# Performance work log

Hardware: AMD Instinct MI355X
Metric: run time of the kernel (lower is better)

## Reference

```python
import math
import jax, jax.numpy as jnp
from jax import lax

D_MODEL = 1024
BATCH = 4
SEQ = 4096
DEPTH = 4

EPS = 1e-6
N_BRANCH = 4
Q_BLOCK = 128

A_PATTERNS = ((128, 1), (512, 4), (2048, 16))
A_GROUPS = len(A_PATTERNS)
A_SLOTS = 6
A_HEAD_DIM = 64
A_HEADS = A_GROUPS * A_SLOTS
A_QKV = A_HEADS * A_HEAD_DIM
A_WIDTH = A_SLOTS * A_HEAD_DIM

B_WIDTH = 384
B_BLOCKS = 6
B_BLOCK_DIM = B_WIDTH // B_BLOCKS
B_CONV = 4
B_CONV_LEFT = 1
B_C = 8.0

C_HEADS = 4
C_HALF = 64
C_VDIM = 2 * C_HALF
C_QK = C_HEADS * 2 * C_HALF
C_WIDTH = C_HEADS * C_VDIM

D_HEADS = 6
D_NOPE = 64
D_ROPE = 32
D_VDIM = 64
D_QLR = 256
D_KVLR = 128
D_WIDTH = D_HEADS * D_VDIM
ROPE_BASE = 10000.0

IN_SPLITS = (
    ("a_q", A_QKV), ("a_k", A_QKV), ("a_v", A_QKV), ("a_g", A_WIDTH),
    ("b_x", B_WIDTH), ("b_g", B_WIDTH),
    ("c_q", C_QK), ("c_k", C_QK), ("c_v", C_WIDTH), ("c_g", C_WIDTH),
    ("d_cq", D_QLR), ("d_ckv", D_KVLR), ("d_kr", D_ROPE), ("d_g", D_WIDTH),
    ("gate", N_BRANCH * D_MODEL),
)
IN_WIDTH = sum(size for _, size in IN_SPLITS)


def rmsnorm(x, g):
    xf = x.astype(jnp.float32)
    y = xf * lax.rsqrt(jnp.mean(xf * xf, axis=-1, keepdims=True) + EPS)
    return (y * g.astype(jnp.float32)).astype(x.dtype)


def alibi_slopes(n):
    return jnp.asarray([2.0 ** (-8.0 * (i + 1) / n) for i in range(n)], dtype=jnp.float32)


def rope_tables(s):
    inv = ROPE_BASE ** (-jnp.arange(0, D_ROPE, 2, dtype=jnp.float32) / D_ROPE)
    ang = jnp.arange(s, dtype=jnp.float32)[:, None] * inv[None, :]
    return jnp.cos(ang), jnp.sin(ang)


def apply_rope(x, cos, sin):
    x1, x2 = jnp.split(x, 2, axis=-1)
    return jnp.concatenate([x1 * cos - x2 * sin, x1 * sin + x2 * cos], axis=-1)


def split_in(p):
    out, off = {}, 0
    for name, size in IN_SPLITS:
        out[name] = p[..., off:off + size]
        off += size
    return out


def dilated_window_attention(q, k, v, window, dilation, slopes):
    b, s, h, dh = q.shape
    n = window // (2 * dilation)
    L = s // dilation
    nb = -(-L // n)
    Lp = nb * n

    def to_sub(t):
        t = t.reshape(b, L, dilation, h, dh).transpose(0, 2, 3, 1, 4)
        return jnp.pad(t, ((0, 0), (0, 0), (0, 0), (0, Lp - L), (0, 0)))

    def neighbourhood(t):
        t = jnp.pad(to_sub(t), ((0, 0), (0, 0), (0, 0), (n, n), (0, 0)))
        t = t.reshape(b, dilation, h, nb + 2, n, dh)
        return jnp.concatenate([t[:, :, :, :-2], t[:, :, :, 1:-1], t[:, :, :, 2:]], axis=4)

    qs = to_sub(q).reshape(b, dilation, h, nb, n, dh)
    ks, vs = neighbourhood(k), neighbourhood(v)
    qi = jnp.arange(nb)[:, None] * n + jnp.arange(n)[None, :]
    ki = jnp.arange(nb)[:, None] * n - n + jnp.arange(3 * n)[None, :]
    rel = jnp.abs(ki[:, None, :] - qi[:, :, None])
    valid = (rel <= n) & (ki[:, None, :] >= 0) & (ki[:, None, :] < L)
    dist = (rel * dilation).astype(jnp.float32)
    sc = jnp.einsum("brhnqd,brhnkd->brhnqk", qs, ks) * (dh ** -0.5)
    sc = sc - slopes[:, None, None, None] * dist
    sc = jnp.where(valid, sc, -jnp.inf)
    lse = jax.nn.logsumexp(sc, axis=-1)
    o = jnp.einsum("brhnqk,brhnkd->brhnqd", jnp.exp(sc - lse[..., None]), vs)
    o = o.reshape(b, dilation, h, Lp, dh)[:, :, :, :L].transpose(0, 3, 1, 2, 4).reshape(b, s, h, dh)
    lse = lse.reshape(b, dilation, h, Lp)[..., :L].transpose(0, 3, 1, 2).reshape(b, s, h)
    return o, lse


def mixer_a(q, k, v):
    b, s, _ = q.shape
    shp = (b, s, A_GROUPS, A_SLOTS, A_HEAD_DIM)
    q, k, v = q.reshape(shp), k.reshape(shp), v.reshape(shp)
    slopes = alibi_slopes(A_SLOTS)
    outs, lses = [], []
    for g, (window, dilation) in enumerate(A_PATTERNS):
        o, l = dilated_window_attention(q[:, :, g], k[:, :, g], v[:, :, g], window, dilation, slopes)
        outs.append(o)
        lses.append(l)
    wts = jax.nn.softmax(jnp.stack(lses, axis=2), axis=2)
    o = jnp.einsum("bsgh,bsghd->bshd", wts, jnp.stack(outs, axis=2))
    return o.reshape(b, s, A_WIDTH)


def rglru_scan(xc, w_r, b_r, w_i, b_i, lam, reverse):
    b, s, w = xc.shape
    xb = xc.reshape(b, s, B_BLOCKS, B_BLOCK_DIM)
    r = jax.nn.sigmoid(jnp.einsum("bsnc,ncd->bsnd", xb, w_r).reshape(b, s, w) + b_r)
    i = jax.nn.sigmoid(jnp.einsum("bsnc,ncd->bsnd", xb, w_i).reshape(b, s, w) + b_i)
    log_a = -B_C * r * jax.nn.softplus(-lam.astype(jnp.float32))
    a = jnp.exp(log_a)
    u = jnp.sqrt(-jnp.expm1(2.0 * log_a)) * (i * xc)

    def combine(e1, e2):
        a1, u1 = e1
        a2, u2 = e2
        return a1 * a2, a2 * u1 + u2

    _, hseq = lax.associative_scan(combine, (a, u), reverse=reverse, axis=1)
    return hseq


def mixer_b(xb, conv_w, conv_b, w_r, b_r, w_i, b_i, lam):
    s = xb.shape[1]
    xp = jnp.pad(xb, ((0, 0), (B_CONV_LEFT, B_CONV - 1 - B_CONV_LEFT), (0, 0)))
    xc = conv_b + sum(xp[:, j:j + s] * conv_w[j] for j in range(B_CONV))
    h_fwd = rglru_scan(xc, w_r[0], b_r[0], w_i[0], b_i[0], lam[0], reverse=False)
    h_bwd = rglru_scan(xc, w_r[1], b_r[1], w_i[1], b_i[1], lam[1], reverse=True)
    return h_fwd + h_bwd


def mixer_c(q, k, v, lam_q1, lam_k1, lam_q2, lam_k2, subln, layer):
    b, s, _ = q.shape
    nq = s // Q_BLOCK
    q = q.reshape(b, nq, Q_BLOCK, C_HEADS, 2, C_HALF).transpose(1, 0, 2, 3, 4, 5)
    k = k.reshape(b, s, C_HEADS, 2, C_HALF)
    v = v.reshape(b, s, C_HEADS, C_VDIM)
    lam_init = 0.8 - 0.6 * math.exp(-0.3 * layer)
    lam = jnp.exp(jnp.sum(lam_q1 * lam_k1)) - jnp.exp(jnp.sum(lam_q2 * lam_k2)) + lam_init
    slopes = alibi_slopes(C_HEADS)
    pos = jnp.arange(s, dtype=jnp.float32)
    qpos = pos.reshape(nq, Q_BLOCK)

    def block(args):
        qb, qp = args
        sc = jnp.einsum("bqhcd,bkhcd->bhcqk", qb, k) * (C_HALF ** -0.5)
        sc = sc - slopes[None, :, None, None, None] * jnp.abs(qp[:, None] - pos[None, :])
        p = jax.nn.softmax(sc, axis=-1)
        return jnp.einsum("bhqk,bkhd->bqhd", p[:, :, 0] - lam * p[:, :, 1], v)

    o = lax.map(block, (q, qpos))
    o = o.transpose(1, 0, 2, 3, 4).reshape(b, s, C_HEADS, C_VDIM)
    o = rmsnorm(o, subln) * (1.0 - lam_init)
    return o.reshape(b, s, C_WIDTH)


def mixer_d(c_q, c_kv, k_rope, q_norm, kv_norm, w_uq, w_ukv, cos, sin):
    b, s, _ = c_q.shape
    nq = s // Q_BLOCK
    q = jnp.einsum("bsr,re->bse", rmsnorm(c_q, q_norm), w_uq).reshape(b, s, D_HEADS, D_NOPE + D_ROPE)
    kv = jnp.einsum("bsr,re->bse", rmsnorm(c_kv, kv_norm), w_ukv).reshape(b, s, D_HEADS, D_NOPE + D_VDIM)
    q_rope = apply_rope(q[..., D_NOPE:], cos[None, :, None], sin[None, :, None])
    k_nope, v = kv[..., :D_NOPE], kv[..., D_NOPE:]
    k_rope = apply_rope(k_rope, cos[None], sin[None])
    scale = (D_NOPE + D_ROPE) ** -0.5
    qn = q[..., :D_NOPE].reshape(b, nq, Q_BLOCK, D_HEADS, D_NOPE).transpose(1, 0, 2, 3, 4)
    qr = q_rope.reshape(b, nq, Q_BLOCK, D_HEADS, D_ROPE).transpose(1, 0, 2, 3, 4)

    def block(args):
        qnb, qrb = args
        sc = (jnp.einsum("bqhd,bkhd->bhqk", qnb, k_nope)
              + jnp.einsum("bqhr,bkr->bhqk", qrb, k_rope)) * scale
        p = jax.nn.softmax(sc, axis=-1)
        return jnp.einsum("bhqk,bkhd->bqhd", p, v)

    o = lax.map(block, (qn, qr))
    return o.transpose(1, 0, 2, 3, 4).reshape(b, s, D_WIDTH)


def setup_inputs(seed: int = 0) -> dict:
    key = jax.random.key(seed)
    ks = jax.random.split(key, 28)
    f32 = jnp.float32

    def nrm(k, shape, scale):
        return jax.random.normal(k, shape, f32) * scale

    def gain(k, shape):
        return 1.0 + 0.02 * jax.random.normal(k, shape, f32)

    a0 = jax.random.uniform(ks[11], (DEPTH, 2, B_WIDTH), f32, 0.9, 0.999)
    return {
        "x": nrm(ks[0], (BATCH, SEQ, D_MODEL), 1.0),
        "norm_pre": gain(ks[1], (DEPTH, D_MODEL)),
        "norm_post": gain(ks[2], (DEPTH, D_MODEL)),
        "w_in": nrm(ks[3], (DEPTH, D_MODEL, IN_WIDTH), D_MODEL ** -0.5),
        "conv_w": nrm(ks[4], (DEPTH, B_CONV, B_WIDTH), B_CONV ** -0.5),
        "conv_b": nrm(ks[5], (DEPTH, B_WIDTH), 0.01),
        "lru_wr": nrm(ks[6], (DEPTH, 2, B_BLOCKS, B_BLOCK_DIM, B_BLOCK_DIM), B_BLOCK_DIM ** -0.5),
        "lru_br": nrm(ks[7], (DEPTH, 2, B_WIDTH), 0.01),
        "lru_wi": nrm(ks[8], (DEPTH, 2, B_BLOCKS, B_BLOCK_DIM, B_BLOCK_DIM), B_BLOCK_DIM ** -0.5),
        "lru_bi": nrm(ks[9], (DEPTH, 2, B_WIDTH), 0.01),
        "lru_lambda": jnp.log(a0) - jnp.log1p(-a0),
        "diff_lam_q1": nrm(ks[12], (DEPTH, C_HALF), 0.1),
        "diff_lam_k1": nrm(ks[13], (DEPTH, C_HALF), 0.1),
        "diff_lam_q2": nrm(ks[14], (DEPTH, C_HALF), 0.1),
        "diff_lam_k2": nrm(ks[15], (DEPTH, C_HALF), 0.1),
        "diff_subln": gain(ks[16], (DEPTH, C_VDIM)),
        "mla_q_norm": gain(ks[17], (DEPTH, D_QLR)),
        "mla_kv_norm": gain(ks[18], (DEPTH, D_KVLR)),
        "mla_w_uq": nrm(ks[19], (DEPTH, D_QLR, D_HEADS * (D_NOPE + D_ROPE)), D_QLR ** -0.5),
        "mla_w_ukv": nrm(ks[20], (DEPTH, D_KVLR, D_HEADS * (D_NOPE + D_VDIM)), D_KVLR ** -0.5),
        "w_br_a": nrm(ks[21], (DEPTH, A_WIDTH, D_MODEL), A_WIDTH ** -0.5),
        "w_br_b": nrm(ks[22], (DEPTH, B_WIDTH, D_MODEL), B_WIDTH ** -0.5),
        "w_br_c": nrm(ks[23], (DEPTH, C_WIDTH, D_MODEL), C_WIDTH ** -0.5),
        "w_br_d": nrm(ks[24], (DEPTH, D_WIDTH, D_MODEL), D_WIDTH ** -0.5),
        "b_gate": nrm(ks[25], (DEPTH, N_BRANCH, D_MODEL), 0.01),
        "w_out": nrm(ks[26], (DEPTH, D_MODEL, D_MODEL), D_MODEL ** -0.5),
    }


def reference(x, norm_pre, norm_post, w_in, conv_w, conv_b, lru_wr, lru_br, lru_wi, lru_bi,
              lru_lambda, diff_lam_q1, diff_lam_k1, diff_lam_q2, diff_lam_k2, diff_subln,
              mla_q_norm, mla_kv_norm, mla_w_uq, mla_w_ukv, w_br_a, w_br_b, w_br_c, w_br_d,
              b_gate, w_out):
    b, s, _ = x.shape
    cos, sin = rope_tables(s)
    for l in range(DEPTH):
        h = rmsnorm(x, norm_pre[l])
        p = split_in(jnp.einsum("bsd,de->bse", h, w_in[l], preferred_element_type=jnp.float32))
        y_a = mixer_a(p["a_q"], p["a_k"], p["a_v"]) * jax.nn.silu(p["a_g"])
# ... rest of the reference not shown
```

## Files before the change

### kernel.hip

```cpp
#include <hip/hip_runtime.h>
#include <hip/hip_cooperative_groups.h>
#include <cstdio>
#include <cmath>
namespace cg = cooperative_groups;

#ifndef IM
#define IM 127
#endif
#ifndef ONE_LAUNCH
#define ONE_LAUNCH 1
#endif

typedef unsigned short u16;
typedef short bf16x8 __attribute__((ext_vector_type(8)));
typedef short s16x4 __attribute__((ext_vector_type(4)));
typedef float f32x4 __attribute__((ext_vector_type(4)));
typedef float f32x16 __attribute__((ext_vector_type(16)));
typedef unsigned u32x4 __attribute__((ext_vector_type(4)));
#define DI __device__ __forceinline__
#define LDSP(T, p) ((__attribute__((address_space(3))) T*)(p))

constexpr int NTOK = 16384, SEQ = 4096, DM = 1024, INW = 11552, DEPTH = 4;
constexpr int C_AQ = 0, C_AK = 1152, C_AV = 2304, C_AG = 3456, C_BX = 3840, C_BG = 4224, C_CQ = 4608, C_CK = 5120,
              C_CV = 5632, C_CG = 6144, C_DCQ = 6656, C_DCKV = 6912, C_DKR = 7040, C_DG = 7072, C_GATE = 7456;
// ... 36 lines not shown
constexpr size_t OFF_Y = OFF_SU + SZ_SA;
constexpr size_t SZ_Y = (size_t)NTOK * YW * 2;
constexpr size_t WS_NEED = OFF_Y + SZ_Y;

struct Params {
  const float *x, *norm_pre, *norm_post, *w_in, *conv_w, *conv_b, *lru_wr, *lru_br, *lru_wi, *lru_bi, *lru_lambda,
      *lq1, *lk1, *lq2, *lk2, *subln, *qnorm, *kvnorm, *w_uq, *w_ukv, *w_br_a, *w_br_b, *w_br_c, *w_br_d, *b_gate, *w_out;
  float* out;
  char* ws;
  double inv[16];
  int phase_lo, phase_hi;
};

__shared__ __attribute__((aligned(1024))) char shm[147456];

DI u16 f2bf(float x) { __bf16 b = (__bf16)x; return __builtin_bit_cast(u16, b); }
DI float bf2f(u16 b) { return __uint_as_float(((unsigned)b) << 16); }
DI unsigned pack2(float a, float b) { return (unsigned)f2bf(a) | ((unsigned)f2bf(b) << 16); }
DI float sigmoidf_(float v) { return 1.f / (1.f + __expf(-v)); }
DI float siluf_(float v) { return v / (1.f + __expf(-v)); }
#define MFMA32(a, b, c) __builtin_amdgcn_mfma_f32_32x32x16_bf16((a), (b), (c), 0, 0, 0)
#define MFMA16(a, b, c) __builtin_amdgcn_mfma_f32_16x16x32_bf16((a), (b), (c), 0, 0, 0)
DI int otid() { int t = threadIdx.x; asm volatile("" : "+v"(t)); return t; }
DI int crow(int reg, int h) { return (reg & 3) + 8 * (reg >> 2) + 4 * h; }

DI int next_item(unsigned* ctr) {
  int* s = (int*)(shm + 147456 - 16);
  __syncthreads();
  if (threadIdx.x == 0) *s = (int)atomicAdd(ctr, 1u);
  __syncthreads();
  return *s;
}

DI void transpose_job(const float* __restrict__ src, int K, int N, u16* __restrict__ dst, int ldd, int koff,
                      const float* __restrict__ kscale, float cmul) {
  float(*tile)[65] = (float(*)[65])shm;
  const int ntn = (N + 63) / 64, ntk = K / 64, nt = ntn * ntk, tid = threadIdx.x;
  for (int t = blockIdx.x; t < nt; t += gridDim.x) {
    const int tk = t % ntk, tn = t / ntk, k0 = tk * 64, n0 = tn * 64;
#pragma unroll
    for (int i = 0; i < 8; ++i) {
      const int k = (tid >> 6) + 8 * i, n = n0 + (tid & 63);
      float v = (n < N) ? src[(size_t)(k0 + k) * N + n] : 0.f;
      if (kscale) v *= kscale[k0 + k];
      tile[k][tid & 63] = v * cmul;
    }
    __syncthreads();
    {
      const int n = tid >> 3, kc = (tid & 7) * 8;
      if (n0 + n < N) {
        uint4 o;
        o.x = pack2(tile[kc + 0][n], tile[kc + 1][n]);
// ... 10 lines not shown
DI void phase_prologue(const Params& P) {
  char* ws = P.ws;
  for (int l = 0; l < DEPTH; ++l) {
    transpose_job(P.w_in + (size_t)l * DM * INW, DM, INW, (u16*)(ws + OFF_WINT) + (size_t)l * 11776 * 1024, 1024, 0, nullptr, 1.f);
    transpose_job(P.w_uq + (size_t)l * 256 * 576, 256, 576, (u16*)(ws + OFF_WUQT) + (size_t)l * 768 * 256, 256, 0,
                  P.qnorm + l * 256, 0.10206207261596575f * LOG2E  );
    transpose_job(P.w_ukv + (size_t)l * 128 * 768, 128, 768, (u16*)(ws + OFF_WUKVT) + (size_t)l * 768 * 128, 128, 0,
                  P.kvnorm + l * 128, 1.f);
    u16* wbr = (u16*)(ws + OFF_WBRT) + (size_t)l * 1024 * YW;
    transpose_job(P.w_br_a + (size_t)l * 384 * DM, 384, DM, wbr, YW, Y_A, nullptr, 1.f);
    transpose_job(P.w_br_b + (size_t)l * 384 * DM, 384, DM, wbr, YW, Y_B, nullptr, 1.f);
    transpose_job(P.w_br_c + (size_t)l * 512 * DM, 512, DM, wbr, YW, Y_C, nullptr, 1.f);
    transpose_job(P.w_br_d + (size_t)l * 384 * DM, 384, DM, wbr, YW, Y_D, nullptr, 1.f);
    transpose_job(P.w_out + (size_t)l * DM * DM, DM, DM, (u16*)(ws + OFF_WOUTT) + (size_t)l * DM * DM, DM, 0, nullptr, 1.f);
  }
  const int gtid = blockIdx.x * 512 + threadIdx.x, gn = gridDim.x * 512;
  u16* lruT = (u16*)(ws + OFF_LRUT);
  for (int idx = gtid; idx < DEPTH * 2 * 2 * 6 * 4096; idx += gn) {
    const int c = idx & 63, d = (idx >> 6) & 63, n = (idx >> 12) % 6, ri = ((idx >> 12) / 6) & 1, ld = (idx >> 12) / 12;
    const float* w = ri ? P.lru_wi : P.lru_wr;
    lruT[idx] = f2bf(w[((size_t)(ld * 6 + n) * 64 + c) * 64 + d]);
  }
  float* rope = (float*)(ws + OFF_ROPE);
  for (int idx = gtid; idx < SEQ * 16; idx += gn) {
    const int pos = idx >> 4, i = idx & 15;
    double f = (double)pos * P.inv[i] * 0.15915494309189533577;
    f -= rint(f);
    rope[idx * 2] = __builtin_amdgcn_cosf((float)f);
    rope[idx * 2 + 1] = __builtin_amdgcn_sinf((float)f);
  }
}

DI float wave_sum(float v) {
#pragma unroll
  for (int o = 32; o > 0; o >>= 1) v += __shfl_xor(v, o);
  return v;
}
DI void phase_norm(const Params& P, int l) {
  const int lane = threadIdx.x & 63, gw = blockIdx.x * 8 + (threadIdx.x >> 6), nw = gridDim.x * 8;
  const float* xsrc = (l == 0) ? P.x : P.out;
  const float* oraw = (const float*)(P.ws + OFF_P);
  u16* hb = (u16*)(P.ws + OFF_HB);
  for (int row = gw; row < NTOK; row += nw) {
    float4 xv[4];
#pragma unroll
    for (int i = 0; i < 4; ++i) xv[i] = *(const float4*)(xsrc + (size_t)row * DM + lane * 4 + i * 256);
    if (l > 0) {
      float4 ov[4];
      float ss = 0.f;
#pragma unroll
      for (int i = 0; i < 4; ++i) {
        ov[i] = *(const float4*)(oraw + (size_t)row * DM + lane * 4 + i * 256);
        ss += ov[i].x * ov[i].x + ov[i].y * ov[i].y + ov[i].z * ov[i].z + ov[i].w * ov[i].w;
      }
// ... 129 lines not shown
        else if (kind == 3) { v0 = sigmoidf_(v0 + bg.x); v1 = sigmoidf_(v1 + bg.y); v2 = sigmoidf_(v2 + bg.z); v3 = sigmoidf_(v3 + bg.w); }
        *(uint2*)(p + row * INW + col0 + fq * 4) = uint2{pack2(v0, v1), pack2(v2, v3)};
      }
    }
  }
}

DI float half_max(float x) {
  auto r = __builtin_amdgcn_permlane32_swap(__float_as_uint(x), __float_as_uint(x), false, false);
  return fmaxf(__uint_as_float(r[0]), __uint_as_float(r[1]));
}
DI float half_sum(float x) {
  auto r = __builtin_amdgcn_permlane32_swap(__float_as_uint(x), __float_as_uint(x), false, false);
  return __uint_as_float(r[0]) + __uint_as_float(r[1]);
}
template <int DQK, int DV, typename BiasF>
DI void flash_tile(const bf16x8 (&qf)[DQK / 16], const char* Kt, int KP, const char* Vt, int VP, f32x16 (&o)[DV / 32],
                   float& m, float& lsum, BiasF bias) {
  const int lane = otid() & 63, r = lane & 31, h = lane >> 5;
  f32x16 s[2];
#pragma unroll
  for (int sub = 0; sub < 2; ++sub) {
#pragma unroll
    for (int i = 0; i < 16; ++i) s[sub][i] = 0.f;
#pragma unroll
    for (int ks = 0; ks < DQK / 16; ++ks) {
      const bf16x8 kf = *(const bf16x8*)(Kt + (sub * 32 + r) * KP + ks * 32 + h * 16);
      s[sub] = MFMA32(kf, qf[ks], s[sub]);
    }
  }
  float tmax = -INFINITY;
#pragma unroll
  for (int sub = 0; sub < 2; ++sub)
#pragma unroll
    for (int i = 0; i < 16; ++i) {
      const float v = bias(sub * 32 + crow(i, h), s[sub][i]);
      s[sub][i] = v;
      tmax = fmaxf(tmax, v);
    }
  tmax = half_max(tmax);
  const float m_new = fmaxf(m, tmax);
  const float m_safe = (m_new == -INFINITY) ? 0.f : m_new;
  const float alpha = __builtin_amdgcn_exp2f(m - m_safe);
  float psum = 0.f;
#pragma unroll
// ... 18 lines not shown
  for (int kk = 0; kk < 4; ++kk) {
    const int sub = kk >> 1, s2 = kk & 1;
    u32x4 pu;
#pragma unroll
    for (int jj = 0; jj < 4; ++jj) pu[jj] = pack2(s[sub][8 * s2 + 2 * jj], s[sub][8 * s2 + 2 * jj + 1]);
    const bf16x8 pfv = __builtin_bit_cast(bf16x8, pu);
#pragma unroll
    for (int mt = 0; mt < DV / 32; ++mt) {
      const char* vb = Vt + (kk * 16 + 4 * h + q4) * VP + (mt * 32 + 16 * blk + 4 * p4) * 2;
      const s16x4 lo = __builtin_amdgcn_ds_read_tr16_b64_v4i16(LDSP(s16x4, vb));
      const s16x4 hi = __builtin_amdgcn_ds_read_tr16_b64_v4i16(LDSP(s16x4, vb + 8 * VP));
      const bf16x8 vf = __builtin_shufflevector(lo, hi, 0, 1, 2, 3, 4, 5, 6, 7);
      o[mt] = MFMA32(vf, pfv, o[mt]);
    }
  }
}

DI void a_attn_item(const Params& P, int item) {
  const u16* p = (const u16*)(P.ws + OFF_P);
  u16* Ao = (u16*)(P.ws + OFF_AO);
  float* Alse = (float*)(P.ws + OFF_ALSE);
  const int tid = otid(), lane = tid & 63, w = tid >> 6, r32 = lane & 31, h = lane >> 5;
  const int u = item * 8 + w;
  const int half = u & 1, nbr = (u >> 1) & 63, hi = u >> 7, slot = hi % 6, g = (hi / 6) % 3, b = hi / 18;
  const int dil = (g == 0) ? 1 : (g == 1 ? 4 : 16);
  const int L = SEQ / dil, res = nbr % dil, l0 = (nbr / dil) * 64;
  const float slope = exp2f(-8.f * (float)(slot + 1) / 6.f) * (float)dil * LOG2E;
  const int lq = l0 + half * 32 + r32;
  const size_t qrow = (size_t)b * SEQ + res + dil * lq;
  bf16x8 qf[4];
// ... 80 lines not shown

DI void b_item(const Params& P, int l, int item, int mode) {
  const u16* p = (const u16*)(P.ws + OFF_P);
  float* sA = (float*)(P.ws + OFF_SA);
  float* sU = (float*)(P.ws + OFF_SU);
  u16* Y = (u16*)(P.ws + OFF_Y);
  const u16* lruT = (const u16*)(P.ws + OFF_LRUT);
  const int tid = otid(), lane = tid & 63, w = tid >> 6;
  const int n = item % 6, ck = (item / 6) & 63, b = item / 384;
  const int t0 = ck * 64;
  float(*xs)[64] = (float(*)[64])(shm);
  float(*xcf)[64] = (float(*)[64])(shm + 17408);
  u16(*xcb)[72] = (u16(*)[72])(shm + 33792);
  float(*gt)[64][64] = (float(*)[64][64])(shm + 43008);
  float(*hs)[64][64] = (float(*)[64][64])(shm + 108544);
  for (int idx = tid; idx < 67 * 64; idx += 512) {
    const int rr = idx >> 6, c = idx & 63, t = t0 - 1 + rr;
    xs[rr][c] = (t >= 0 && t < SEQ) ? bf2f(p[((size_t)b * SEQ + t) * INW + C_BX + n * 64 + c]) : 0.f;
  }
  __syncthreads();
  for (int idx = tid; idx < 64 * 64; idx += 512) {
    const int t = idx >> 6, c = idx & 63, ch = n * 64 + c;
    const float* cw = P.conv_w + (size_t)l * 4 * 384 + ch;
    const float v = P.conv_b[l * 384 + ch] + cw[0] * xs[t][c] + cw[384] * xs[t + 1][c] + cw[768] * xs[t + 2][c] + cw[1152] * xs[t + 3][c];
    xcf[t][c] = v;
    xcb[t][c] = f2bf(v);
  }
  __syncthreads();
  {
    const int mat = w & 3, dir = mat >> 1, ri = mat & 1, th = w >> 2, r32 = lane & 31, h = lane >> 5;
    f32x16 acc[2];
#pragma unroll
    for (int nt2 = 0; nt2 < 2; ++nt2)
#pragma unroll
      for (int i = 0; i < 16; ++i) acc[nt2][i] = 0.f;
    const u16* wb = lruT + ((size_t)(((l * 2 + dir) * 2 + ri) * 6 + n) * 64) * 64;
#pragma unroll
    for (int ks = 0; ks < 4; ++ks) {
      const bf16x8 a = *(const bf16x8*)(&xcb[th * 32 + r32][ks * 16 + h * 8]);
// ... 1 lines not shown
      for (int nt2 = 0; nt2 < 2; ++nt2) {
        const bf16x8 bb = *(const bf16x8*)(wb + (size_t)(nt2 * 32 + r32) * 64 + ks * 16 + h * 8);
        acc[nt2] = MFMA32(a, bb, acc[nt2]);
      }
    }
    const float* bias = (ri ? P.lru_bi : P.lru_br) + (l * 2 + dir) * 384 + n * 64;
#pragma unroll
    for (int nt2 = 0; nt2 < 2; ++nt2) {
      const int d = nt2 * 32 + r32;
      const float bv = bias[d];
#pragma unroll
      for (int i = 0; i < 16; ++i) gt[mat][th * 32 + crow(i, h)][d] = sigmoidf_(acc[nt2][i] + bv);
    }
  }
  __syncthreads();
  for (int idx = tid; idx < 2 * 64 * 64; idx += 512) {
    const int dir = idx >> 12, t = (idx >> 6) & 63, d = idx & 63, ch = n * 64 + d;
    const float rg = gt[dir * 2][t][d], ig = gt[dir * 2 + 1][t][d];
    const float lam = P.lru_lambda[(l * 2 + dir) * 384 + ch];
    const float sp = log1pf(__expf(-lam));
    const float log_a = -8.f * rg * sp;
    const float a = __expf(log_a);
    const float u = sqrtf(fmaxf(-expm1f(2.f * log_a), 0.f)) * (ig * xcf[t][d]);
    gt[dir * 2][t][d] = a;
    gt[dir * 2 + 1][t][d] = u;
  }
  __syncthreads();
  if (tid < 128) {
    const int dir = tid >> 6, d = tid & 63, ch = n * 64 + d;
    float hcar = 0.f, pp = 1.f;
    if (mode == 1) {
      if (dir == 0) {
        for (int k = 0; k < ck; ++k) {
          const size_t si = ((size_t)(b * 64 + k) * 2 + 0) * 384 + ch;
          hcar = sA[si] * hcar + sU[si];
        }
      } else {
        for (int k = 63; k > ck; --k) {
          const size_t si = ((size_t)(b * 64 + k) * 2 + 1) * 384 + ch;
          hcar = sA[si] * hcar + sU[si];
        }
      }
    }
    if (dir == 0) {
      for (int t = 0; t < 64; ++t) {
        const float a = gt[0][t][d];
        hcar = a * hcar + gt[1][t][d];
        pp *= a;
        hs[0][t][d] = hcar;
      }
    } else {
      for (int t = 63; t >= 0; --t) {
        const float a = gt[2][t][d];
        hcar = a * hcar + gt[3][t][d];
        pp *= a;
        hs[1][t][d] = hcar;
      }
    }
    if (mode == 0) {
      const size_t si = ((size_t)(b * 64 + ck) * 2 + dir) * 384 + ch;
      sA[si] = pp;
      sU[si] = hcar;
    }
  }
  if (mode == 1) {
    __syncthreads();
    for (int idx = tid; idx < 64 * 64; idx += 512) {
      const int t = idx >> 6, c = idx & 63, ch = n * 64 + c;
      const size_t tok = (size_t)b * SEQ + t0 + t;
      const float v = (hs[0][t][c] + hs[1][t][c]) * bf2f(p[tok * INW + C_BG + ch]);
      Y[tok * YW + Y_B + ch] = f2bf(v);
    }
  }
}

template <bool isq>
DI void dprep_item(const Params& P, int l, int item) {
  const u16* p = (const u16*)(P.ws + OFF_P);
  u16* Dq = (u16*)(P.ws + OFF_DQ);
  u16* Dk = (u16*)(P.ws + OFF_DK);
  u16* Dv = (u16*)(P.ws + OFF_DV);
  const float* rope = (const float*)(P.ws + OFF_ROPE);
  const int tid = otid(), wid = tid >> 6, lane = tid & 63, wr = wid >> 2, wc = wid & 3, fr = lane & 15, fq = lane >> 4;
  const int it = item, pm = it / 3, pn = it % 3;
  constexpr int K = isq ? 256 : 128;
  const u16* A = p + (size_t)pm * 256 * INW + (isq ? C_DCQ : C_DCKV);
// ... 82 lines not shown
    }
  }
}

DI void c_attn_item(const Params& P, int l, int item) {
  const u16* p = (const u16*)(P.ws + OFF_P);
  u16* Y = (u16*)(P.ws + OFF_Y);
  const int tid = otid(), lane = tid & 63, w = tid >> 6, r32 = lane & 31, h = lane >> 5;
  const int qb = item & 31, hh = (item >> 5) & 3, b = item >> 7;
  const int cmap = w >> 2, q0 = qb * 128 + (w & 3) * 32;
  const size_t qrow = (size_t)b * SEQ + q0 + r32;
  const float slope = exp2f(-2.f * (float)(hh + 1)) * LOG2E;
  bf16x8 qf[4];
#pragma unroll
  for (int ks = 0; ks < 4; ++ks) qf[ks] = *(const bf16x8*)(p + qrow * INW + C_CQ + hh * 128 + cmap * 64 + ks * 16 + h * 8);
  constexpr int KP = 272, STG = 2 * 64 * KP;
  f32x16 o[4];
#pragma unroll
  for (int mt = 0; mt < 4; ++mt)
#pragma unroll
    for (int i = 0; i < 16; ++i) o[mt][i] = 0.f;
  float m = -INFINITY, lsum = 0.f;
  const u16* kvbase = p + (size_t)b * SEQ * INW + hh * 128;
  uint4 st0, st1, st2, st3;
  const int crr = tid >> 4, cch = tid & 15;
#define gload(kt)                                                                                       \
  do {                                                                                                  \
    const u16* g0 = kvbase + (size_t)((kt) * 64 + crr) * INW + cch * 8;                                 \
    st0 = *(const uint4*)(g0 + C_CK);                                                                   \
    st1 = *(const uint4*)(g0 + (size_t)32 * INW + C_CK);                                                \
    st2 = *(const uint4*)(g0 + C_CV);                                                                   \
    st3 = *(const uint4*)(g0 + (size_t)32 * INW + C_CV);                                                \
  } while (0)
#define lstore(buf)                                                                                     \
  do {                                                                                                  \
    char* l0 = shm + (buf) * STG + crr * KP + cch * 16;                                                 \
    *(uint4*)(l0) = st0;                                                                                \
    *(uint4*)(l0 + 32 * KP) = st1;                                                                      \
    *(uint4*)(l0 + 64 * KP) = st2;                                                                      \
    *(uint4*)(l0 + 96 * KP) = st3;                                                                      \
  } while (0)
  gload(0);
  lstore(0);
  __syncthreads();
  const float qpos = (float)(q0 + r32);
  for (int kt = 0; kt < 64; ++kt) {
    const int cur = kt & 1;
    if (kt + 1 < 64) gload(kt + 1);
    const float kbase = (float)(kt * 64);
    flash_tile<64, 128>(qf, shm + cur * STG + cmap * 128, KP, shm + cur * STG + 64 * KP, KP, o, m, lsum,
                        [&](int key, float v) { return v - slope * fabsf(qpos - (kbase + (float)key)); });
    if (kt + 1 < 64) lstore(cur ^ 1);
    __syncthreads();
  }
#undef gload
#undef lstore
  float* ex = (float*)(shm + 2 * STG);
  const float inv = 1.f / lsum;
  if (cmap == 1) {
#pragma unroll
    for (int mt = 0; mt < 4; ++mt)
#pragma unroll
      for (int i = 0; i < 16; ++i) ex[((w & 3) * 64 + mt * 16 + i) * 64 + lane] = o[mt][i] * inv;
  }
  __syncthreads();
  if (cmap == 0) {
    float d1 = 0.f, d2 = 0.f;
    {
      const float a1 = P.lq1[l * 64 + lane] * P.lk1[l * 64 + lane], a2 = P.lq2[l * 64 + lane] * P.lk2[l * 64 + lane];
      d1 = wave_sum(a1);
      d2 = wave_sum(a2);
// ... 26 lines not shown
  }
}

DI void d_attn_item(const Params& P, int item) {
  const u16* p = (const u16*)(P.ws + OFF_P);
  const u16* Dq = (const u16*)(P.ws + OFF_DQ);
  const u16* Dk = (const u16*)(P.ws + OFF_DK);
  const u16* Dv = (const u16*)(P.ws + OFF_DV);
  u16* Y = (u16*)(P.ws + OFF_Y);
  const int tid = otid(), lane = tid & 63, w = tid >> 6, r32 = lane & 31, h = lane >> 5;
  const int qb = item & 15, hh = (item >> 4) % 6, b = (item >> 4) / 6;
  const size_t qrow = (size_t)b * SEQ + qb * 256 + w * 32 + r32;
  bf16x8 qf[6];
#pragma unroll
  for (int ks = 0; ks < 6; ++ks) qf[ks] = *(const bf16x8*)(Dq + qrow * 576 + hh * 96 + ks * 16 + h * 8);
  constexpr int KP = 208, VP = 144, STG = 64 * KP + 64 * VP;
  f32x16 o[2];
#pragma unroll
  for (int mt = 0; mt < 2; ++mt)
#pragma unroll
    for (int i = 0; i < 16; ++i) o[mt][i] = 0.f;
  float m = -INFINITY, lsum = 0.f;
  const u16* kb = Dk + (size_t)b * SEQ * 576 + hh * 96;
  const u16* vb = Dv + (size_t)b * SEQ * 384 + hh * 64;
  uint4 st0, st1, st2 = uint4{0, 0, 0, 0};
  const int r0 = tid / 12, c0 = tid % 12;
  const int i1 = tid + 512, i2 = tid + 1024;
  const bool k1 = i1 < 768, has2 = i2 < 1280;
  const int r1 = k1 ? i1 / 12 : (i1 - 768) >> 3, c1 = k1 ? i1 % 12 : (i1 - 768) & 7;
  const int r2 = (i2 - 768) >> 3, c2 = (i2 - 768) & 7;
  const u16* gp0 = kb + (size_t)r0 * 576 + c0 * 8;
  const u16* gp1 = k1 ? kb + (size_t)r1 * 576 + c1 * 8 : vb + (size_t)r1 * 384 + c1 * 8;
  const size_t gs1 = k1 ? 64 * 576 : 64 * 384;
  const u16* gp2 = vb + (size_t)r2 * 384 + c2 * 8;
  const int lo0 = r0 * KP + c0 * 16, lo1 = k1 ? r1 * KP + c1 * 16 : 64 * KP + r1 * VP + c1 * 16, lo2 = 64 * KP + r2 * VP + c2 * 16;
#define gload(kt)                                                     \
  do {                                                                \
    st0 = *(const uint4*)(gp0 + (size_t)(kt) * 64 * 576);             \
    st1 = *(const uint4*)(gp1 + (size_t)(kt) * gs1);                  \
    if (has2) st2 = *(const uint4*)(gp2 + (size_t)(kt) * 64 * 384);   \
  } while (0)
#define lstore(buf)                                                   \
  do {                                                                \
    *(uint4*)(shm + (buf) * STG + lo0) = st0;                         \
    *(uint4*)(shm + (buf) * STG + lo1) = st1;                         \
    if (has2) *(uint4*)(shm + (buf) * STG + lo2) = st2;               \
  } while (0)
  gload(0);
  lstore(0);
  __syncthreads();
  for (int kt = 0; kt < 64; ++kt) {
    const int cur = kt & 1;
    if (kt + 1 < 64) gload(kt + 1);
    flash_tile<96, 64>(qf, shm + cur * STG, KP, shm + cur * STG + 64 * KP, VP, o, m, lsum, [&](int, float v) { return v; });
    if (kt + 1 < 64) lstore(cur ^ 1);
    __syncthreads();
  }
#undef gload
#undef lstore
  const float inv = 1.f / lsum;
#pragma unroll
  for (int mt = 0; mt < 2; ++mt)
#pragma unroll
    for (int g4 = 0; g4 < 4; ++g4) {
      const int dv0 = mt * 32 + 8 * g4 + 4 * h;
      const uint2 gg = *(const uint2*)(p + qrow * INW + C_DG + hh * 64 + dv0);
      uint2 ov;
      ov.x = pack2(o[mt][4 * g4] * inv * bf2f(gg.x & 0xffff), o[mt][4 * g4 + 1] * inv * bf2f(gg.x >> 16));
      ov.y = pack2(o[mt][4 * g4 + 2] * inv * bf2f(gg.y & 0xffff), o[mt][4 * g4 + 3] * inv * bf2f(gg.y >> 16));
      *(uint2*)(Y + qrow * YW + Y_D + hh * 64 + dv0) = ov;
    }
}

DI void phase_prep(const Params& P, int l, int coff = 0) {
  unsigned* ctr = (unsigned*)(P.ws + OFF_CTR) + (l * 2 + 0) + coff;
  constexpr int N_D = 384, N_B = 1536, N_A = 1152;
  for (;;) {
    const int item = next_item(ctr);
    if (item >= N_D + N_B + N_A) break;
    if (item < 192) { if (IM & 1) dprep_item<true>(P, l, item); }
    else if (item < N_D) { if (IM & 1) dprep_item<false>(P, l, item - 192); }
    else if (item < N_D + N_B) { if (IM & 2) b_item(P, l, item - N_D, 0); }
    else { if (IM & 4) a_attn_item(P, item - N_D - N_B); }
  }
}
DI void phase_attn(const Params& P, int l, int coff = 0) {
  unsigned* ctr = (unsigned*)(P.ws + OFF_CTR) + (l * 2 + 1) + coff;
  constexpr int N_C = 512, N_D = 384, N_B = 1536, N_A = 128;
  for (;;) {
    const int item = next_item(ctr);
    if (item >= N_C + N_D + N_B + N_A) break;
    if (item < N_C) { if (IM & 8) c_attn_item(P, l, item); }
    else if (item < N_C + N_D) { if (IM & 16) d_attn_item(P, item - N_C); }
    else if (item < N_C + N_D + N_B) { if (IM & 32) b_item(P, l, item - N_C - N_D, 1); }
    else { if (IM & 64) a_combine_item(P, item - N_C - N_D - N_B); }
  }
}

DI void phase_merge(const Params& P, int l) {
  const u16* p = (const u16*)(P.ws + OFF_P);
  const u16* Y = (const u16*)(P.ws + OFF_Y);
  const u16* wT = (const u16*)(P.ws + OFF_WBRT) + (size_t)l * 1024 * YW;
  u16* mrg = (u16*)(P.ws + OFF_HB);
  const int tid = otid(), wid = tid >> 6, lane = tid & 63, wr = wid >> 2, wc = wid & 3, fr = lane & 15, fq = lane >> 4;
  for (int t = blockIdx.x; t < 64 * 8; t += gridDim.x) {
    const int pn = t & 7, pm = t >> 3;
    f32x4 mg[8][2];
#pragma unroll
    for (int m = 0; m < 8; ++m)
#pragma unroll
// ... 59 lines not shown

__global__ void __launch_bounds__(512, 2) mixer_megakernel(Params P) {
  cg::grid_group grid = cg::this_grid();
  for (int ph = P.phase_lo; ph < P.phase_hi; ++ph) {
    if (ph > P.phase_lo) grid.sync();
#ifndef ONLY
#define ONLY -1
#endif
    if (ph == 0) { if (ONLY<0||ONLY==0) phase_prologue(P); continue; }
    if (ph == NPHASE - 1) { if (ONLY<0||ONLY==1) phase_norm(P, DEPTH); continue; }
    const int l = (ph - 1) / 6, s = (ph - 1) % 6;
#ifdef REP
    if (s == REP) {
      switch (s) {
        case 1: phase_inproj(P, l); break;
        case 2: phase_prep(P, l, 16); break;
        case 3: phase_attn(P, l, 16); break;
        case 4: phase_merge(P, l); break;
        case 5: phase_outproj(P, l); break;
      }
      grid.sync();
    }
#endif
    switch (s) {
      case 0: if (ONLY<0||ONLY==1) phase_norm(P, l); break;
      case 1: if (ONLY<0||ONLY==2) phase_inproj(P, l); break;
      case 2: if (ONLY<0||ONLY==3) phase_prep(P, l); break;
      case 3: if (ONLY<0||ONLY==4) phase_attn(P, l); break;
      case 4: if (ONLY<0||ONLY==5) phase_merge(P, l); break;
      default: if (ONLY<0||ONLY==6) phase_outproj(P, l); break;
    }
  }
// ... 37 lines not shown
```

Baseline: 8.381 ms.

## Software-pipeline QK ahead of softmax in C/D attention and streamline RG-LRU item

New measurement: 7.688 ms. 1.09x faster.

```diff
diff --git a/kernel.hip b/kernel.hip
--- a/kernel.hip
+++ b/kernel.hip
@@ -6,6 +6,9 @@
 
 #ifndef IM
 #define IM 127
+#endif
+#ifndef REPIM
+#define REPIM 127
 #endif
 #ifndef ONE_LAUNCH
 #define ONE_LAUNCH 1
@@ -74,14 +77,16 @@
 
 __shared__ __attribute__((aligned(1024))) char shm[147456];
 
+DI int otid() { int t = threadIdx.x; asm volatile("" : "+v"(t)); return t; }
 DI u16 f2bf(float x) { __bf16 b = (__bf16)x; return __builtin_bit_cast(u16, b); }
 DI float bf2f(u16 b) { return __uint_as_float(((unsigned)b) << 16); }
-DI unsigned pack2(float a, float b) { return (unsigned)f2bf(a) | ((unsigned)f2bf(b) << 16); }
+typedef __bf16 bf16x2_t __attribute__((ext_vector_type(2)));
+typedef float f32x2_t __attribute__((ext_vector_type(2)));
+DI unsigned pack2(float a, float b) { f32x2_t f = {a, b}; bf16x2_t r = __builtin_convertvector(f, bf16x2_t); return __builtin_bit_cast(unsigned, r); }
 DI float sigmoidf_(float v) { return 1.f / (1.f + __expf(-v)); }
 DI float siluf_(float v) { return v / (1.f + __expf(-v)); }
 #define MFMA32(a, b, c) __builtin_amdgcn_mfma_f32_32x32x16_bf16((a), (b), (c), 0, 0, 0)
 #define MFMA16(a, b, c) __builtin_amdgcn_mfma_f32_16x16x32_bf16((a), (b), (c), 0, 0, 0)
-DI int otid() { int t = threadIdx.x; asm volatile("" : "+v"(t)); return t; }
 DI int crow(int reg, int h) { return (reg & 3) + 8 * (reg >> 2) + 4 * h; }
 
 DI int next_item(unsigned* ctr) {
@@ -95,7 +100,7 @@
 DI void transpose_job(const float* __restrict__ src, int K, int N, u16* __restrict__ dst, int ldd, int koff,
                       const float* __restrict__ kscale, float cmul) {
   float(*tile)[65] = (float(*)[65])shm;
-  const int ntn = (N + 63) / 64, ntk = K / 64, nt = ntn * ntk, tid = threadIdx.x;
+  const int ntn = (N + 63) / 64, ntk = K / 64, nt = ntn * ntk, tid = otid();
   for (int t = blockIdx.x; t < nt; t += gridDim.x) {
     const int tk = t % ntk, tn = t / ntk, k0 = tk * 64, n0 = tn * 64;
 #pragma unroll
@@ -136,7 +141,7 @@
     transpose_job(P.w_br_d + (size_t)l * 384 * DM, 384, DM, wbr, YW, Y_D, nullptr, 1.f);
     transpose_job(P.w_out + (size_t)l * DM * DM, DM, DM, (u16*)(ws + OFF_WOUTT) + (size_t)l * DM * DM, DM, 0, nullptr, 1.f);
   }
-  const int gtid = blockIdx.x * 512 + threadIdx.x, gn = gridDim.x * 512;
+  const int gtid = blockIdx.x * 512 + otid(), gn = gridDim.x * 512;
   u16* lruT = (u16*)(ws + OFF_LRUT);
   for (int idx = gtid; idx < DEPTH * 2 * 2 * 6 * 4096; idx += gn) {
     const int c = idx & 63, d = (idx >> 6) & 63, n = (idx >> 12) % 6, ri = ((idx >> 12) / 6) & 1, ld = (idx >> 12) / 12;
@@ -159,7 +164,7 @@
   return v;
 }
 DI void phase_norm(const Params& P, int l) {
-  const int lane = threadIdx.x & 63, gw = blockIdx.x * 8 + (threadIdx.x >> 6), nw = gridDim.x * 8;
+  const int tid_ = otid(), lane = tid_ & 63, gw = blockIdx.x * 8 + (tid_ >> 6), nw = gridDim.x * 8;
   const float* xsrc = (l == 0) ? P.x : P.out;
   const float* oraw = (const float*)(P.ws + OFF_P);
   u16* hb = (u16*)(P.ws + OFF_HB);
@@ -319,11 +324,9 @@
   auto r = __builtin_amdgcn_permlane32_swap(__float_as_uint(x), __float_as_uint(x), false, false);
   return __uint_as_float(r[0]) + __uint_as_float(r[1]);
 }
-template <int DQK, int DV, typename BiasF>
-DI void flash_tile(const bf16x8 (&qf)[DQK / 16], const char* Kt, int KP, const char* Vt, int VP, f32x16 (&o)[DV / 32],
-                   float& m, float& lsum, BiasF bias) {
-  const int lane = otid() & 63, r = lane & 31, h = lane >> 5;
-  f32x16 s[2];
+template <int DQK>
+DI void qk_tile(const bf16x8 (&qf)[DQK / 16], const char* Kt, int KP, f32x16 (&s)[2], int lane) {
+  const int r = lane & 31, h = lane >> 5;
 #pragma unroll
   for (int sub = 0; sub < 2; ++sub) {
 #pragma unroll
@@ -334,6 +337,10 @@
       s[sub] = MFMA32(kf, qf[ks], s[sub]);
     }
   }
+}
+template <int DV, typename BiasF>
+DI void softmax_pv(f32x16 (&s)[2], const char* Vt, int VP, f32x16 (&o)[DV / 32], float& m, float& lsum, BiasF bias, int lane) {
+  const int h = lane >> 5;
   float tmax = -INFINITY;
 #pragma unroll
   for (int sub = 0; sub < 2; ++sub)
@@ -382,6 +389,15 @@
       o[mt] = MFMA32(vf, pfv, o[mt]);
     }
   }
+}
+
+template <int DQK, int DV, typename BiasF>
+DI void flash_tile(const bf16x8 (&qf)[DQK / 16], const char* Kt, int KP, const char* Vt, int VP, f32x16 (&o)[DV / 32],
+                   float& m, float& lsum, BiasF bias) {
+  const int lane = otid() & 63;
+  f32x16 s[2];
+  qk_tile<DQK>(qf, Kt, KP, s, lane);
+  softmax_pv<DV>(s, Vt, VP, o, m, lsum, bias, lane);
 }
 
 DI void a_attn_item(const Params& P, int item) {
@@ -492,15 +508,56 @@
   u16(*xcb)[72] = (u16(*)[72])(shm + 33792);
   float(*gt)[64][64] = (float(*)[64][64])(shm + 43008);
   float(*hs)[64][64] = (float(*)[64][64])(shm + 108544);
-  for (int idx = tid; idx < 67 * 64; idx += 512) {
-    const int rr = idx >> 6, c = idx & 63, t = t0 - 1 + rr;
-    xs[rr][c] = (t >= 0 && t < SEQ) ? bf2f(p[((size_t)b * SEQ + t) * INW + C_BX + n * 64 + c]) : 0.f;
-  }
-  __syncthreads();
-  for (int idx = tid; idx < 64 * 64; idx += 512) {
-    const int t = idx >> 6, c = idx & 63, ch = n * 64 + c;
-    const float* cw = P.conv_w + (size_t)l * 4 * 384 + ch;
-    const float v = P.conv_b[l * 384 + ch] + cw[0] * xs[t][c] + cw[384] * xs[t + 1][c] + cw[768] * xs[t + 2][c] + cw[1152] * xs[t + 3][c];
+  (void)hs;
+  float* spv = (float*)(shm + 141312);
+  float* cin = (float*)(shm + 141824);
+  if (mode == 1) {
+    float* la = (float*)(shm + 43008);
+    {
+      float tmp[32];
+#pragma unroll
+      for (int i = 0; i < 32; ++i) {
+        const int idx = tid + 512 * i;
+        const int k = idx >> 8, r = idx & 255, isu = r >> 7, dd = r & 127, dir = dd >> 6, d = dd & 63;
+        const size_t si = ((size_t)(b * 64 + k) * 2 + dir) * 384 + n * 64 + d;
+        tmp[i] = isu ? sU[si] : sA[si];
+      }
+#pragma unroll
+      for (int i = 0; i < 32; ++i) la[tid + 512 * i] = tmp[i];
+    }
+    __syncthreads();
+    if (tid < 128) {
+      const int dir = tid >> 6;
+      float hc = 0.f;
+      if (dir == 0) {
+        for (int k = 0; k < ck; ++k) hc = la[k * 256 + tid] * hc + la[k * 256 + 128 + tid];
+      } else {
+        for (int k = 63; k > ck; --k) hc = la[k * 256 + tid] * hc + la[k * 256 + 128 + tid];
+      }
+      cin[tid] = hc;
+    }
+  }
+  {
+    u16 tmp[9];
+#pragma unroll
+    for (int i = 0; i < 9; ++i) {
+      const int idx = tid + 512 * i, rr = idx >> 6, c = idx & 63, t = t0 - 1 + rr;
+      tmp[i] = (idx < 67 * 64 && t >= 0 && t < SEQ) ? p[((size_t)b * SEQ + t) * INW + C_BX + n * 64 + c] : (u16)0;
+    }
+#pragma unroll
+    for (int i = 0; i < 9; ++i) {
+      const int idx = tid + 512 * i, rr = idx >> 6, c = idx & 63;
+      if (idx < 67 * 64) xs[rr][c] = bf2f(tmp[i]);
+    }
+  }
+  const int cch = n * 64 + (tid & 63);
+  const float* cwp = P.conv_w + (size_t)l * 4 * 384 + cch;
+  const float cw0 = cwp[0], cw1 = cwp[384], cw2 = cwp[768], cw3 = cwp[1152], cbv = P.conv_b[l * 384 + cch];
+  __syncthreads();
+#pragma unroll
+  for (int i = 0; i < 8; ++i) {
+    const int idx = tid + 512 * i, t = idx >> 6, c = idx & 63;
+    const float v = cbv + cw0 * xs[t][c] + cw1 * xs[t + 1][c] + cw2 * xs[t + 2][c] + cw3 * xs[t + 3][c];
     xcf[t][c] = v;
     xcb[t][c] = f2bf(v);
   }
@@ -532,47 +589,42 @@
     }
   }
   __syncthreads();
+  if (tid < 128) {
+    const int dir = tid >> 6, d = tid & 63;
+    const float lam = P.lru_lambda[(l * 2 + dir) * 384 + n * 64 + d];
+    spv[tid] = log1pf(__expf(-lam));
+  }
+  __syncthreads();
   for (int idx = tid; idx < 2 * 64 * 64; idx += 512) {
-    const int dir = idx >> 12, t = (idx >> 6) & 63, d = idx & 63, ch = n * 64 + d;
+    const int dir = idx >> 12, t = (idx >> 6) & 63, d = idx & 63;
     const float rg = gt[dir * 2][t][d], ig = gt[dir * 2 + 1][t][d];
-    const float lam = P.lru_lambda[(l * 2 + dir) * 384 + ch];
-    const float sp = log1pf(__expf(-lam));
-    const float log_a = -8.f * rg * sp;
+    const float log_a = -8.f * rg * spv[dir * 64 + d];
+    const float x2 = 2.f * log_a;
     const float a = __expf(log_a);
-    const float u = sqrtf(fmaxf(-expm1f(2.f * log_a), 0.f)) * (ig * xcf[t][d]);
+    const float om = (x2 > -0.0625f) ? -x2 * (1.f + x2 * (0.5f + x2 * (0.16666667f + x2 * 0.041666668f))) : 1.f - __expf(x2);
+    const float u = __builtin_amdgcn_sqrtf(fmaxf(om, 0.f)) * (ig * xcf[t][d]);
     gt[dir * 2][t][d] = a;
     gt[dir * 2 + 1][t][d] = u;
   }
   __syncthreads();
   if (tid < 128) {
     const int dir = tid >> 6, d = tid & 63, ch = n * 64 + d;
-    float hcar = 0.f, pp = 1.f;
-    if (mode == 1) {
-      if (dir == 0) {
-        for (int k = 0; k < ck; ++k) {
-          const size_t si = ((size_t)(b * 64 + k) * 2 + 0) * 384 + ch;
-          hcar = sA[si] * hcar + sU[si];
-        }
-      } else {
-        for (int k = 63; k > ck; --k) {
-          const size_t si = ((size_t)(b * 64 + k) * 2 + 1) * 384 + ch;
-          hcar = sA[si] * hcar + sU[si];
-        }
-      }
-    }
-    if (dir == 0) {
-      for (int t = 0; t < 64; ++t) {
-        const float a = gt[0][t][d];
-        hcar = a * hcar + gt[1][t][d];
-        pp *= a;
-        hs[0][t][d] = hcar;
-      }
-    } else {
-      for (int t = 63; t >= 0; --t) {
-        const float a = gt[2][t][d];
-        hcar = a * hcar + gt[3][t][d];
-        pp *= a;
-        hs[1][t][d] = hcar;
+    float hcar = (mode == 1) ? cin[tid] : 0.f, pp = 1.f;
+#pragma unroll 1
+    for (int tb = 0; tb < 64; tb += 16) {
+      float av[16], uv[16];
+#pragma unroll
+      for (int j = 0; j < 16; ++j) {
+        const int t = dir ? 63 - (tb + j) : tb + j;
+        av[j] = gt[dir * 2][t][d];
+        uv[j] = gt[dir * 2 + 1][t][d];
+      }
+#pragma unroll
+      for (int j = 0; j < 16; ++j) {
+        const int t = dir ? 63 - (tb + j) : tb + j;
+        hcar = av[j] * hcar + uv[j];
+        pp *= av[j];
+        if (mode == 1) gt[dir * 2][t][d] = hcar;
       }
     }
     if (mode == 0) {
@@ -583,11 +635,17 @@
   }
   if (mode == 1) {
     __syncthreads();
-    for (int idx = tid; idx < 64 * 64; idx += 512) {
-      const int t = idx >> 6, c = idx & 63, ch = n * 64 + c;
+    u16 gb[8];
+#pragma unroll
+    for (int i = 0; i < 8; ++i) {
+      const int idx = tid + 512 * i, t = idx >> 6, c = idx & 63;
+      gb[i] = p[((size_t)b * SEQ + t0 + t) * INW + C_BG + n * 64 + c];
+    }
+#pragma unroll
+    for (int i = 0; i < 8; ++i) {
+      const int idx = tid + 512 * i, t = idx >> 6, c = idx & 63;
       const size_t tok = (size_t)b * SEQ + t0 + t;
-      const float v = (hs[0][t][c] + hs[1][t][c]) * bf2f(p[tok * INW + C_BG + ch]);
-      Y[tok * YW + Y_B + ch] = f2bf(v);
+      Y[tok * YW + Y_B + n * 64 + c] = f2bf((gt[0][t][c] + gt[2][t][c]) * bf2f(gb[i]));
     }
   }
 }
@@ -700,7 +758,7 @@
   bf16x8 qf[4];
 #pragma unroll
   for (int ks = 0; ks < 4; ++ks) qf[ks] = *(const bf16x8*)(p + qrow * INW + C_CQ + hh * 128 + cmap * 64 + ks * 16 + h * 8);
-  constexpr int KP = 272, STG = 2 * 64 * KP;
+  constexpr int KP = 272;
   f32x16 o[4];
 #pragma unroll
   for (int mt = 0; mt < 4; ++mt)
@@ -708,39 +766,44 @@
     for (int i = 0; i < 16; ++i) o[mt][i] = 0.f;
   float m = -INFINITY, lsum = 0.f;
   const u16* kvbase = p + (size_t)b * SEQ * INW + hh * 128;
-  uint4 st0, st1, st2, st3;
+  uint4 k0r, k1r, v0r, v1r;
   const int crr = tid >> 4, cch = tid & 15;
-#define gload(kt)                                                                                       \
-  do {                                                                                                  \
-    const u16* g0 = kvbase + (size_t)((kt) * 64 + crr) * INW + cch * 8;                                 \
-    st0 = *(const uint4*)(g0 + C_CK);                                                                   \
-    st1 = *(const uint4*)(g0 + (size_t)32 * INW + C_CK);                                                \
-    st2 = *(const uint4*)(g0 + C_CV);                                                                   \
-    st3 = *(const uint4*)(g0 + (size_t)32 * INW + C_CV);                                                \
-  } while (0)
-#define lstore(buf)                                                                                     \
-  do {                                                                                                  \
-    char* l0 = shm + (buf) * STG + crr * KP + cch * 16;                                                 \
-    *(uint4*)(l0) = st0;                                                                                \
-    *(uint4*)(l0 + 32 * KP) = st1;                                                                      \
-    *(uint4*)(l0 + 64 * KP) = st2;                                                                      \
-    *(uint4*)(l0 + 96 * KP) = st3;                                                                      \
-  } while (0)
-  gload(0);
-  lstore(0);
+  const u16* g0 = kvbase + (size_t)crr * INW + cch * 8;
+  char* lk = shm + crr * KP + cch * 16;
+  char* lv = shm + 2 * 64 * KP + crr * KP + cch * 16;
+#define KLOAD(kt) do { k0r = *(const uint4*)(g0 + (size_t)(kt) * 64 * INW + C_CK); k1r = *(const uint4*)(g0 + (size_t)((kt) * 64 + 32) * INW + C_CK); } while (0)
+#define VLOAD(kt) do { v0r = *(const uint4*)(g0 + (size_t)(kt) * 64 * INW + C_CV); v1r = *(const uint4*)(g0 + (size_t)((kt) * 64 + 32) * INW + C_CV); } while (0)
+#define KSTORE(buf) do { *(uint4*)(lk + (buf) * 64 * KP) = k0r; *(uint4*)(lk + (buf) * 64 * KP + 32 * KP) = k1r; } while (0)
+#define VSTORE(buf) do { *(uint4*)(lv + (buf) * 64 * KP) = v0r; *(uint4*)(lv + (buf) * 64 * KP + 32 * KP) = v1r; } while (0)
+  KLOAD(0); VLOAD(0);
+  KSTORE(0); VSTORE(0);
+  KLOAD(1);
+  KSTORE(1);
   __syncthreads();
   const float qpos = (float)(q0 + r32);
+  f32x16 sc[2];
+  qk_tile<64>(qf, shm + cmap * 128, KP, sc, lane);
+#pragma unroll 1
   for (int kt = 0; kt < 64; ++kt) {
     const int cur = kt & 1;
-    if (kt + 1 < 64) gload(kt + 1);
+    if (kt + 2 < 64) KLOAD(kt + 2);
+    if (kt + 1 < 64) VLOAD(kt + 1);
+    f32x16 sn[2];
+    qk_tile<64>(qf, shm + (cur ^ 1) * 64 * KP + cmap * 128, KP, sn, lane);
     const float kbase = (float)(kt * 64);
-    flash_tile<64, 128>(qf, shm + cur * STG + cmap * 128, KP, shm + cur * STG + 64 * KP, KP, o, m, lsum,
-                        [&](int key, float v) { return v - slope * fabsf(qpos - (kbase + (float)key)); });
-    if (kt + 1 < 64) lstore(cur ^ 1);
+    softmax_pv<128>(sc, shm + 2 * 64 * KP + cur * 64 * KP, KP, o, m, lsum,
+                    [&](int key, float v) { return v - slope * fabsf(qpos - (kbase + (float)key)); }, lane);
+    if (kt + 2 < 64) KSTORE(cur);
+    if (kt + 1 < 64) VSTORE(cur ^ 1);
     __syncthreads();
-  }
-#undef gload
-#undef lstore
+#pragma unroll
+    for (int sub = 0; sub < 2; ++sub) sc[sub] = sn[sub];
+  }
+#undef KLOAD
+#undef VLOAD
+#undef KSTORE
+#undef VSTORE
+  constexpr int STG = 2 * 64 * KP;
   float* ex = (float*)(shm + 2 * STG);
   const float inv = 1.f / lsum;
   if (cmap == 1) {
@@ -797,7 +860,7 @@
   bf16x8 qf[6];
 #pragma unroll
   for (int ks = 0; ks < 6; ++ks) qf[ks] = *(const bf16x8*)(Dq + qrow * 576 + hh * 96 + ks * 16 + h * 8);
-  constexpr int KP = 208, VP = 144, STG = 64 * KP + 64 * VP;
+  constexpr int KP = 208, VP = 144;
   f32x16 o[2];
 #pragma unroll
   for (int mt = 0; mt < 2; ++mt)
@@ -806,41 +869,44 @@
   float m = -INFINITY, lsum = 0.f;
   const u16* kb = Dk + (size_t)b * SEQ * 576 + hh * 96;
   const u16* vb = Dv + (size_t)b * SEQ * 384 + hh * 64;
-  uint4 st0, st1, st2 = uint4{0, 0, 0, 0};
-  const int r0 = tid / 12, c0 = tid % 12;
-  const int i1 = tid + 512, i2 = tid + 1024;
-  const bool k1 = i1 < 768, has2 = i2 < 1280;
-  const int r1 = k1 ? i1 / 12 : (i1 - 768) >> 3, c1 = k1 ? i1 % 12 : (i1 - 768) & 7;
-  const int r2 = (i2 - 768) >> 3, c2 = (i2 - 768) & 7;
-  const u16* gp0 = kb + (size_t)r0 * 576 + c0 * 8;
-  const u16* gp1 = k1 ? kb + (size_t)r1 * 576 + c1 * 8 : vb + (size_t)r1 * 384 + c1 * 8;
-  const size_t gs1 = k1 ? 64 * 576 : 64 * 384;
-  const u16* gp2 = vb + (size_t)r2 * 384 + c2 * 8;
-  const int lo0 = r0 * KP + c0 * 16, lo1 = k1 ? r1 * KP + c1 * 16 : 64 * KP + r1 * VP + c1 * 16, lo2 = 64 * KP + r2 * VP + c2 * 16;
-#define gload(kt)                                                     \
-  do {                                                                \
-    st0 = *(const uint4*)(gp0 + (size_t)(kt) * 64 * 576);             \
-    st1 = *(const uint4*)(gp1 + (size_t)(kt) * gs1);                  \
-    if (has2) st2 = *(const uint4*)(gp2 + (size_t)(kt) * 64 * 384);   \
-  } while (0)
-#define lstore(buf)                                                   \
-  do {                                                                \
-    *(uint4*)(shm + (buf) * STG + lo0) = st0;                         \
-    *(uint4*)(shm + (buf) * STG + lo1) = st1;                         \
-    if (has2) *(uint4*)(shm + (buf) * STG + lo2) = st2;               \
-  } while (0)
-  gload(0);
-  lstore(0);
-  __syncthreads();
+  uint4 k0r, k1r = uint4{0, 0, 0, 0}, v0r;
+  const bool hask1 = tid < 256;
+  const int kr0 = tid / 12, kc0 = tid % 12, kr1 = (tid + 512) / 12, kc1 = (tid + 512) % 12, vr = tid >> 3, vc = tid & 7;
+  const u16* gk0 = kb + (size_t)kr0 * 576 + kc0 * 8;
+  const u16* gk1 = kb + (size_t)kr1 * 576 + kc1 * 8;
+  const u16* gv0 = vb + (size_t)vr * 384 + vc * 8;
+  char* lk0 = shm + kr0 * KP + kc0 * 16;
+  char* lk1 = shm + kr1 * KP + kc1 * 16;
+  char* lv0 = shm + 2 * 64 * KP + vr * VP + vc * 16;
+#define KLOAD(kt) do { k0r = *(const uint4*)(gk0 + (size_t)(kt) * 64 * 576); if (hask1) k1r = *(const uint4*)(gk1 + (size_t)(kt) * 64 * 576); } while (0)
+#define VLOAD(kt) do { v0r = *(const uint4*)(gv0 + (size_t)(kt) * 64 * 384); } while (0)
+#define KSTORE(buf) do { *(uint4*)(lk0 + (buf) * 64 * KP) = k0r; if (hask1) *(uint4*)(lk1 + (buf) * 64 * KP) = k1r; } while (0)
+#define VSTORE(buf) do { *(uint4*)(lv0 + (buf) * 64 * VP) = v0r; } while (0)
+  KLOAD(0); VLOAD(0);
+  KSTORE(0); VSTORE(0);
+  KLOAD(1);
+  KSTORE(1);
+  __syncthreads();
+  f32x16 sc[2];
+  qk_tile<96>(qf, shm, KP, sc, lane);
+#pragma unroll 1
   for (int kt = 0; kt < 64; ++kt) {
     const int cur = kt & 1;
-    if (kt + 1 < 64) gload(kt + 1);
-    flash_tile<96, 64>(qf, shm + cur * STG, KP, shm + cur * STG + 64 * KP, VP, o, m, lsum, [&](int, float v) { return v; });
-    if (kt + 1 < 64) lstore(cur ^ 1);
+    if (kt + 2 < 64) KLOAD(kt + 2);
+    if (kt + 1 < 64) VLOAD(kt + 1);
+    f32x16 sn[2];
+    qk_tile<96>(qf, shm + (cur ^ 1) * 64 * KP, KP, sn, lane);
+    softmax_pv<64>(sc, shm + 2 * 64 * KP + cur * 64 * VP, VP, o, m, lsum, [&](int, float v) { return v; }, lane);
+    if (kt + 2 < 64) KSTORE(cur);
+    if (kt + 1 < 64) VSTORE(cur ^ 1);
     __syncthreads();
-  }
-#undef gload
-#undef lstore
+#pragma unroll
+    for (int sub = 0; sub < 2; ++sub) sc[sub] = sn[sub];
+  }
+#undef KLOAD
+#undef VLOAD
+#undef KSTORE
+#undef VSTORE
   const float inv = 1.f / lsum;
 #pragma unroll
   for (int mt = 0; mt < 2; ++mt)
@@ -855,28 +921,28 @@
     }
 }
 
-DI void phase_prep(const Params& P, int l, int coff = 0) {
+DI void phase_prep(const Params& P, int l, int coff = 0, int im = IM) {
   unsigned* ctr = (unsigned*)(P.ws + OFF_CTR) + (l * 2 + 0) + coff;
   constexpr int N_D = 384, N_B = 1536, N_A = 1152;
   for (;;) {
     const int item = next_item(ctr);
     if (item >= N_D + N_B + N_A) break;
-    if (item < 192) { if (IM & 1) dprep_item<true>(P, l, item); }
-    else if (item < N_D) { if (IM & 1) dprep_item<false>(P, l, item - 192); }
-    else if (item < N_D + N_B) { if (IM & 2) b_item(P, l, item - N_D, 0); }
-    else { if (IM & 4) a_attn_item(P, item - N_D - N_B); }
-  }
-}
-DI void phase_attn(const Params& P, int l, int coff = 0) {
+    if (item < 192) { if (im & 1) dprep_item<true>(P, l, item); }
+    else if (item < N_D) { if (im & 1) dprep_item<false>(P, l, item - 192); }
+    else if (item < N_D + N_B) { if (im & 2) b_item(P, l, item - N_D, 0); }
+    else { if (im & 4) a_attn_item(P, item - N_D - N_B); }
+  }
+}
+DI void phase_attn(const Params& P, int l, int coff = 0, int im = IM) {
   unsigned* ctr = (unsigned*)(P.ws + OFF_CTR) + (l * 2 + 1) + coff;
   constexpr int N_C = 512, N_D = 384, N_B = 1536, N_A = 128;
   for (;;) {
     const int item = next_item(ctr);
     if (item >= N_C + N_D + N_B + N_A) break;
-    if (item < N_C) { if (IM & 8) c_attn_item(P, l, item); }
-    else if (item < N_C + N_D) { if (IM & 16) d_attn_item(P, item - N_C); }
-    else if (item < N_C + N_D + N_B) { if (IM & 32) b_item(P, l, item - N_C - N_D, 1); }
-    else { if (IM & 64) a_combine_item(P, item - N_C - N_D - N_B); }
+    if (item < N_C) { if (im & 8) c_attn_item(P, l, item); }
+    else if (item < N_C + N_D) { if (im & 16) d_attn_item(P, item - N_C); }
+    else if (item < N_C + N_D + N_B) { if (im & 32) b_item(P, l, item - N_C - N_D, 1); }
+    else { if (im & 64) a_combine_item(P, item - N_C - N_D - N_B); }
   }
 }
 
@@ -966,8 +1032,8 @@
     if (s == REP) {
       switch (s) {
         case 1: phase_inproj(P, l); break;
-        case 2: phase_prep(P, l, 16); break;
-        case 3: phase_attn(P, l, 16); break;
+        case 2: phase_prep(P, l, 16, REPIM); break;
+        case 3: phase_attn(P, l, 16, REPIM); break;
         case 4: phase_merge(P, l); break;
         case 5: phase_outproj(P, l); break;
       }
```
